# Optimization experiments

Measured on AMD Instinct MI355X. Metric: run time of the kernel, lower is better.

The kernel has to match this reference:

```python
import math
import jax, jax.numpy as jnp
from jax import lax

D_MODEL = 1024
BATCH = 8
SEQ = 8192
DEPTH = 2

CTX_LEN = 256
GRID_W = 64
QBLOCK = 128
WINDOW = 128
ROPE_THETA = 10000.0
EPS = 1e-6
NEG_INF = -1e30
D_FF = 2816
N_SUBLAYERS = 3
N_BRANCH = 4

HEAD_DIM = 64
GQA_HEADS = 4
GQA_KV_HEADS = 2
MLA_HEADS = 4
MLA_Q_RANK = 256
MLA_KV_RANK = 128
MLA_NOPE = 64
MLA_ROPE = 32
MLA_V = 64
DIFF_HEADS = 4
DIFF_QK = 32
DIFF_V = 2 * DIFF_QK
SWA_HEADS = 4
SWA_KV_HEADS = 2
BRANCH_W = 256

GQA_COLS = (GQA_HEADS + 2 * GQA_KV_HEADS) * HEAD_DIM
MLA_COLS = MLA_Q_RANK + MLA_KV_RANK + MLA_ROPE
DIFF_COLS = DIFF_HEADS * (4 * DIFF_QK + DIFF_V)
SWA_COLS = (SWA_HEADS + 2 * SWA_KV_HEADS) * HEAD_DIM
GATE_COLS = N_BRANCH * D_MODEL
IN_SPLITS = [GQA_COLS, GQA_COLS + MLA_COLS, GQA_COLS + MLA_COLS + DIFF_COLS,
             GQA_COLS + MLA_COLS + DIFF_COLS + SWA_COLS]
IN_COLS = IN_SPLITS[-1] + GATE_COLS

GQA_SCALE = HEAD_DIM ** -0.5
MLA_SCALE = (MLA_NOPE + MLA_ROPE) ** -0.5
DIFF_SCALE = DIFF_QK ** -0.5


def rms_norm(x, g):
    xf = x.astype(jnp.float32)
    y = xf * lax.rsqrt(jnp.mean(xf * xf, axis=-1, keepdims=True) + EPS)
    return (y * g.astype(jnp.float32)).astype(x.dtype)


def adaln(x, g, shift, scale):
    return rms_norm(x, g) * (1 + scale[:, None, :]) + shift[:, None, :]


def swiglu(x, w_gate, w_up, w_down):
    return (jax.nn.silu(x @ w_gate) * (x @ w_up)) @ w_down


def ffn_half(x, mod_s, g_pre, g_post, w_gate, w_up, w_down):
    u = adaln(x, g_pre, mod_s[:, 0], mod_s[:, 1])
    return x + 0.5 * mod_s[:, 2][:, None, :] * rms_norm(swiglu(u, w_gate, w_up, w_down), g_post)


def axial_rope_tables(n_tokens, rot_dim):
    rows = n_tokens // GRID_W
    row = jnp.repeat(jnp.arange(rows, dtype=jnp.float32), GRID_W)
    col = jnp.tile(jnp.arange(GRID_W, dtype=jnp.float32), rows)
    half = rot_dim // 2
    inv_freq = ROPE_THETA ** (-jnp.arange(0, half, 2, dtype=jnp.float32) / half)
    ang_r = row[:, None] * inv_freq[None, :]
    ang_c = col[:, None] * inv_freq[None, :]
    return (jnp.cos(ang_r), jnp.sin(ang_r), jnp.cos(ang_c), jnp.sin(ang_c))


def _rotate(x, cos, sin):
    n = x.shape[-1] // 2
    x1, x2 = x[..., :n], x[..., n:]
    cos, sin = cos[:, None, :], sin[:, None, :]
    return jnp.concatenate([x1 * cos - x2 * sin, x2 * cos + x1 * sin], axis=-1)


def apply_axial_rope(x, rope):
    if rope is None:
        return x
    cos_r, sin_r, cos_c, sin_c = rope
    h = x.shape[-1] // 2
    out = jnp.concatenate([_rotate(x[..., :h], cos_r, sin_r), _rotate(x[..., h:], cos_c, sin_c)], axis=-1)
    return out.astype(x.dtype)


def q_heads(q, n_kv):
    B, T, H, d = q.shape
    return q.reshape(B, T, n_kv, H // n_kv, d).transpose(0, 2, 3, 1, 4)


def kv_heads(k):
    return k.transpose(0, 2, 1, 3)


def merge_heads(o):
    B, K, G, T, d = o.shape
    return o.transpose(0, 3, 1, 2, 4).reshape(B, T, K * G * d)


def gqa_proj(h, n_heads, n_kv, rope, q_gain=None, k_gain=None):
    B, T, _ = h.shape
    q, k, v = jnp.split(h, [n_heads * HEAD_DIM, (n_heads + n_kv) * HEAD_DIM], axis=-1)
    q = q.reshape(B, T, n_heads, HEAD_DIM)
    k = k.reshape(B, T, n_kv, HEAD_DIM)
    v = v.reshape(B, T, n_kv, HEAD_DIM)
    if q_gain is not None:
        q = rms_norm(q, q_gain)
        k = rms_norm(k, k_gain)
    q = apply_axial_rope(q, rope)
    k = apply_axial_rope(k, rope)
    return q_heads(q, n_kv), kv_heads(k), kv_heads(v)


def mla_proj(h, q_gain, kv_gain, w_uq, w_ukv, rope):
    B, T, _ = h.shape
    c_q, c_kv, k_pe = jnp.split(h, [MLA_Q_RANK, MLA_Q_RANK + MLA_KV_RANK], axis=-1)
    q = (rms_norm(c_q, q_gain) @ w_uq).reshape(B, T, MLA_HEADS, MLA_NOPE + MLA_ROPE)
    kv = (rms_norm(c_kv, kv_gain) @ w_ukv).reshape(B, T, MLA_HEADS, MLA_NOPE + MLA_V)
    q_nope, q_pe = q[..., :MLA_NOPE], q[..., MLA_NOPE:]
    k_nope, v = kv[..., :MLA_NOPE], kv[..., MLA_NOPE:]
    q_pe = apply_axial_rope(q_pe, rope)
    k_pe = apply_axial_rope(k_pe[:, :, None, :], rope)
    q = jnp.concatenate([q_nope, q_pe], axis=-1)
    k = jnp.concatenate([k_nope, jnp.broadcast_to(k_pe, (B, T, MLA_HEADS, MLA_ROPE))], axis=-1)
    return q_heads(q, MLA_HEADS), kv_heads(k), kv_heads(v)


def diff_proj(h, rope):
    B, T, _ = h.shape
    q, k, v = jnp.split(h, [2 * DIFF_HEADS * DIFF_QK, 4 * DIFF_HEADS * DIFF_QK], axis=-1)
    q = apply_axial_rope(q.reshape(B, T, 2 * DIFF_HEADS, DIFF_QK), rope).reshape(B, T, DIFF_HEADS, 2, DIFF_QK)
    k = apply_axial_rope(k.reshape(B, T, 2 * DIFF_HEADS, DIFF_QK), rope).reshape(B, T, DIFF_HEADS, 2, DIFF_QK)
    v = v.reshape(B, T, DIFF_HEADS, DIFF_V)
    return (q_heads(q[..., 0, :], DIFF_HEADS), q_heads(q[..., 1, :], DIFF_HEADS),
            kv_heads(k[..., 0, :]), kv_heads(k[..., 1, :]), kv_heads(v))


def sweep_query_blocks(block_fn, *qs):
    S = qs[0].shape[-2]
    nb = S // QBLOCK

    def split(a):
        return jnp.moveaxis(a.reshape(a.shape[:-2] + (nb, QBLOCK, a.shape[-1])), -3, 0)

    out = lax.map(lambda xs: block_fn(xs[0], *xs[1]), (jnp.arange(nb), tuple(split(a) for a in qs)))
    out = jnp.moveaxis(out, 0, -3)
    return out.reshape(out.shape[:-3] + (S, out.shape[-1]))


def _scores(q, k, scale):
    return jnp.einsum('bkgqd,bktd->bkgqt', q, k, preferred_element_type=jnp.float32) * scale


def _weigh(p, v):
    return jnp.einsum('bkgqt,bktd->bkgqd', p.astype(v.dtype), v)


def _sink_column(sink, s):
    return jnp.broadcast_to(sink.astype(jnp.float32)[None, :, :, None, None], s.shape[:-1] + (1,))


def dense_attention(q, k, v, scale, sink=None):
    def block(b, qb):
        s = _scores(qb, k, scale)
        if sink is None:
            return _weigh(jax.nn.softmax(s, axis=-1), v)
        p = jax.nn.softmax(jnp.concatenate([s, _sink_column(sink, s)], axis=-1), axis=-1)[..., :-1]
        return _weigh(p, v)
    return sweep_query_blocks(block, q)


def diff_attention(q1, q2, k1, k2, v, lam, scale):
    def block(b, q1b, q2b):
        p = (jax.nn.softmax(_scores(q1b, k1, scale), axis=-1)
             - lam * jax.nn.softmax(_scores(q2b, k2, scale), axis=-1))
        return _weigh(p, v)
    return sweep_query_blocks(block, q1, q2)


def window_attention(q, k, v, k_ctx, v_ctx, sink, scale):
    S = q.shape[-2]
    pad = ((0, 0), (0, 0), (QBLOCK, QBLOCK), (0, 0))
    k_pad, v_pad = jnp.pad(k, pad), jnp.pad(v, pad)
    qi = jnp.arange(QBLOCK)[:, None]
    kj = jnp.arange(3 * QBLOCK)[None, :]
    band = jnp.abs(kj - qi - QBLOCK) <= WINDOW

    def block(b, qb):
        kb = lax.dynamic_slice_in_dim(k_pad, b * QBLOCK, 3 * QBLOCK, axis=2)
        vb = lax.dynamic_slice_in_dim(v_pad, b * QBLOCK, 3 * QBLOCK, axis=2)
        j = (b - 1) * QBLOCK + kj
        allowed = band & (j >= 0) & (j < S)
        s_lat = jnp.where(allowed, _scores(qb, kb, scale), NEG_INF)
        s_ctx = _scores(qb, k_ctx, scale)
        s = jnp.concatenate([s_ctx, s_lat, _sink_column(sink, s_lat)], axis=-1)
        p = jax.nn.softmax(s, axis=-1)[..., :-1]
        return _weigh(p, jnp.concatenate([v_ctx, vb], axis=2))
    return sweep_query_blocks(block, q)


def diff_finish(o, gain, lam_init):
    return merge_heads(rms_norm(o, gain) * (1 - lam_init))


def diff_lambda_init(layer):
    return 0.8 - 0.6 * math.exp(-0.3 * layer)


def merge_branches(h_gate, outs, w_branch, w_out):
    g = jax.nn.sigmoid(h_gate.reshape(h_gate.shape[:-1] + (N_BRANCH, D_MODEL)))
    y = g[..., 0, :] * (outs[0] @ w_branch[0])
    for i in range(1, N_BRANCH):
        y = y + g[..., i, :] * (outs[i] @ w_branch[i])
    return y @ w_out


def token_mixers(u, u_c, w_in, gqa_q_norm, gqa_k_norm, mla_q_norm, mla_kv_norm, mla_w_uq, mla_w_ukv,
                 diff_lambda, diff_subln, swa_sink, w_branch, w_out, lam_init, ropes, need_ctx):
    h = jnp.split(u @ w_in, IN_SPLITS, axis=-1)
    hc = jnp.split(u_c @ w_in, IN_SPLITS, axis=-1)
    sink = swa_sink.reshape(SWA_KV_HEADS, SWA_HEADS // SWA_KV_HEADS)
    lf = diff_lambda.astype(jnp.float32)
    lam = jnp.exp(jnp.sum(lf[0] * lf[1])) - jnp.exp(jnp.sum(lf[2] * lf[3])) + lam_init

    def cat(a_ctx, a_lat):
        return jnp.concatenate([a_ctx, a_lat], axis=2)

    qa, ka, va = gqa_proj(h[0], GQA_HEADS, GQA_KV_HEADS, ropes[HEAD_DIM], gqa_q_norm, gqa_k_norm)
    qa_c, ka_c, va_c = gqa_proj(hc[0], GQA_HEADS, GQA_KV_HEADS, None, gqa_q_norm, gqa_k_norm)
    qm, km, vm = mla_proj(h[1], mla_q_norm, mla_kv_norm, mla_w_uq, mla_w_ukv, ropes[MLA_ROPE])
    qm_c, km_c, vm_c = mla_proj(hc[1], mla_q_norm, mla_kv_norm, mla_w_uq, mla_w_ukv, None)
    q1, q2, k1, k2, vd = diff_proj(h[2], ropes[DIFF_QK])
    q1_c, q2_c, k1_c, k2_c, vd_c = diff_proj(hc[2], None)
    qs, ks, vs = gqa_proj(h[3], SWA_HEADS, SWA_KV_HEADS, ropes[HEAD_DIM])
    qs_c, ks_c, vs_c = gqa_proj(hc[3], SWA_HEADS, SWA_KV_HEADS, None)

    outs = [merge_heads(dense_attention(qa, cat(ka_c, ka), cat(va_c, va), GQA_SCALE)),
            merge_heads(dense_attention(qm, cat(km_c, km), cat(vm_c, vm), MLA_SCALE)),
            diff_finish(diff_attention(q1, q2, cat(k1_c, k1), cat(k2_c, k2), cat(vd_c, vd), lam, DIFF_SCALE),
                        diff_subln, lam_init),
            merge_heads(window_attention(qs, ks, vs, ks_c, vs_c, sink, GQA_SCALE))]
    y = merge_branches(h[4], outs, w_branch, w_out)
    if not need_ctx:
        return y, None
    outs_c = [merge_heads(dense_attention(qa_c, ka_c, va_c, GQA_SCALE)),
              merge_heads(dense_attention(qm_c, km_c, vm_c, MLA_SCALE)),
              diff_finish(diff_attention(q1_c, q2_c, k1_c, k2_c, vd_c, lam, DIFF_SCALE), diff_subln, lam_init),
              merge_heads(dense_attention(qs_c, ks_c, vs_c, GQA_SCALE, sink))]
    return y, merge_branches(hc[4], outs_c, w_branch, w_out)

# ... rest of the reference not shown
```

## Files before the change

### kernel.hip

```cpp
#include <hip/hip_runtime.h>
#include <hip/hip_cooperative_groups.h>
#include <cstdio>
#include <cstdint>
namespace cg = cooperative_groups;

#define LAS __attribute__((address_space(3)))
typedef unsigned short bf16_t;
typedef short bf16x8 __attribute__((ext_vector_type(8)));
typedef short s16x4 __attribute__((ext_vector_type(4)));
typedef float f32x4 __attribute__((ext_vector_type(4)));
typedef float f32x16 __attribute__((ext_vector_type(16)));
typedef unsigned u32x4 __attribute__((ext_vector_type(4)));
typedef unsigned u32x2 __attribute__((ext_vector_type(2)));

constexpr int DM = 1024, NB = 8, SEQ = 8192, CTX = 256, RPB = SEQ + CTX, R = NB * RPB, DFF = 2816;
constexpr int NHIN = 2304, INCOLS = 6304, GATE0 = 2208;
constexpr int MODW = 9216;
constexpr float EPS = 1e-6f;
constexpr float LOG2E = 1.4426950408889634f;
constexpr float QS_GQA = 0.125f * LOG2E, QS_MLA = 0.10206207261596577f * LOG2E, QS_DIFF = 0.17677669529663687f * LOG2E;

constexpr size_t MiB = 1u << 20;
constexpr size_t WS_MOD = 0;
constexpr size_t WS_XC = 2 * MiB;
constexpr size_t WS_W = 10 * MiB;
constexpr size_t W_GU = 0, W_GU_SZ = (size_t)5632 * 1024 * 2;
constexpr size_t W_D = W_GU + 2 * W_GU_SZ, W_D_SZ = (size_t)1024 * 2816 * 2;
constexpr size_t W_IN = W_D + 2 * W_D_SZ, W_IN_SZ = (size_t)NHIN * 1024 * 2;
constexpr size_t W_G = W_IN + W_IN_SZ, W_G_SZ = (size_t)4096 * 1024 * 2;
constexpr size_t W_BR = W_G + W_G_SZ;
constexpr size_t W_OUT = W_BR + W_G_SZ, W_OUT_SZ = (size_t)1024 * 1024 * 2;
constexpr size_t W_MLA = W_OUT + W_OUT_SZ, W_MLA_SZ = (size_t)1024 * 384 * 2;
constexpr size_t W_LAYER = W_MLA + W_MLA_SZ;
static_assert(WS_W + 2 * W_LAYER <= 124 * MiB, "weights");
constexpr size_t ROWBUF = (size_t)R * 1024 * 2;
constexpr size_t WS_U = 124 * MiB;
constexpr size_t WS_Y = WS_U + ROWBUF;
constexpr size_t WS_BIG = WS_Y + ROWBUF;
constexpr size_t WS_OUTS = WS_BIG + (size_t)R * NHIN * 2;
constexpr size_t WS_VT = WS_OUTS + ROWBUF;
constexpr size_t WS_GSCR = WS_VT + (size_t)NB * 768 * RPB * 2;
constexpr size_t WS_END = WS_GSCR + 256 * 131072;
static_assert(WS_END <= 1024 * MiB, "ws");
static_assert(WS_BIG + (size_t)R * DFF * 2 <= WS_END, "H");

constexpr int LDS_BYTES = 147456;

__device__ __forceinline__ unsigned f2bf(float f) { unsigned u = __builtin_bit_cast(unsigned, f); return (u + 0x7fffu + ((u >> 16) & 1u)) >> 16; }
__device__ __forceinline__ unsigned pk2(float lo, float hi) { return f2bf(lo) | (f2bf(hi) << 16); }
__device__ __forceinline__ float bf2f(unsigned short h) { return __builtin_bit_cast(float, (unsigned)h << 16); }
__device__ __forceinline__ float bflo(unsigned w) { return __builtin_bit_cast(float, w << 16); }
__device__ __forceinline__ float bfhi(unsigned w) { return __builtin_bit_cast(float, w & 0xffff0000u); }
__device__ __forceinline__ float wave_sum(float v) {
#pragma unroll
    for (int o = 1; o < 64; o <<= 1) v += __shfl_xor(v, o);
    return v;
}
__device__ __forceinline__ int ptid() { int t = threadIdx.x; asm volatile("" : "+v"(t)); return t; }
__device__ __forceinline__ float fexp2(float x) { return __builtin_amdgcn_exp2f(x); }
__device__ __forceinline__ float frcp(float x) { return __builtin_amdgcn_rcpf(x); }
__device__ __forceinline__ float sigmoidf_(float x) { return frcp(1.f + fexp2(-x * LOG2E)); }

namespace pg8 {
constexpr int BM = 256, BK = 64, HALF = 128, HTB = HALF * BK * 2, STAGE_BYTES = 8 * HTB, NXCD = 8, WGM = 8;
__device__ __forceinline__ int lds_byte(int r, int c) { const int st = (r >> 4) * 2 + (c >> 5), rr = r & 15, cc = c & 31, ob = rr * 64 + cc * 2; return st * 1024 + (ob ^ (((ob >> 9) & 1) << 5)); }
__device__ __forceinline__ void stage_rc(int b, int& Rr, int& C) { const int st = b / 1024, sb = b % 1024, swz = sb ^ (((sb >> 9) & 1) << 5); Rr = (st >> 1) * 16 + swz / 64; C = (st & 1) * 32 + (swz % 64) / 2; }
__device__ __forceinline__ int perm32(int rho) { const int n = rho >> 4, i = rho & 15; return 8 * (i >> 2) + 4 * n + (i & 3); }

struct Unit { int pm, pn, kind; };
struct Gemm { const bf16_t* A; const bf16_t* Bt; const bf16_t* A2; const bf16_t* Bt2; int lda, ldb, K; };

struct StaticOrder {
    int nM, nN, nwg, G, c, dual;
    __device__ void init(int M, int N, int G_, int c_, int dual_) { nM = M / BM; nN = N / BM; nwg = nM * nN; G = G_; c = c_; dual = dual_; }
    __device__ bool next(int i, Unit& u) const {
        const int ii = dual ? (i >> 1) : i;
        u.kind = dual ? (i & 1) : 0;
        const long L = (long)ii * G + c; if (L >= nwg) return false;
        int wgid = (int)L; { const int q = nwg / NXCD, r = nwg % NXCD, xcd = wgid % NXCD, off = wgid / NXCD; wgid = (xcd < r ? xcd * (q + 1) : r * (q + 1) + (xcd - r) * q) + off; }
        const int nig = WGM * nN, gid = wgid / nig, fm = gid * WGM, gsz = (nM - fm) < WGM ? (nM - fm) : WGM;
        u.pm = fm + ((wgid % nig) % gsz); u.pn = (wgid % nig) / gsz; return true;
    }
};

typedef float f32x2_t __attribute__((ext_vector_type(2))); typedef __bf16 bf16x2_t __attribute__((ext_vector_type(2)));
__device__ __forceinline__ unsigned cvt_pk_bf16(float lo, float hi) { f32x2_t v = {lo, hi}; bf16x2_t b = __builtin_convertvector(v, bf16x2_t); return __builtin_bit_cast(unsigned, b); }

struct Epi {
    int mode; bf16_t* O; int ldc; u32x4* scr;
    __device__ __forceinline__ void operator()(const f32x4 (&acc)[2][2][4][2], const Unit& u, int wr, int wc, int fr, int fq) const {
        const int row0 = u.pm * BM + wr * 64 + fr;
        if (mode == 0) {
            const int col0 = u.pn * BM + wc * 32 + 8 * fq;
#pragma unroll
            for (int ai = 0; ai < 2; ++ai)
#pragma unroll
                for (int m = 0; m < 4; ++m) { bf16_t* rowp = O + (size_t)(row0 + ai * HALF + m * 16) * ldc + col0;
#pragma unroll
                    for (int bj = 0; bj < 2; ++bj) { const f32x4 v0 = acc[ai][bj][m][0], v1 = acc[ai][bj][m][1];
                        u32x4 w; w.x = cvt_pk_bf16(v0[0], v0[1]); w.y = cvt_pk_bf16(v0[2], v0[3]); w.z = cvt_pk_bf16(v1[0], v1[1]); w.w = cvt_pk_bf16(v1[2], v1[3]);
                        *(u32x4*)(rowp + bj * HALF) = w; } }
        } else if (mode == 1) {
            const int col0 = u.pn * HALF + wc * 32 + 8 * fq;
#pragma unroll
            for (int ai = 0; ai < 2; ++ai)
#pragma unroll
                for (int m = 0; m < 4; ++m) { bf16_t* rowp = O + (size_t)(row0 + ai * HALF + m * 16) * ldc + col0;
                    float h[8];
#pragma unroll
                    for (int n = 0; n < 2; ++n)
#pragma unroll
                        for (int e = 0; e < 4; ++e) { const float g = acc[ai][0][m][n][e], up = acc[ai][1][m][n][e]; h[n * 4 + e] = g * sigmoidf_(g) * up; }
                    u32x4 w; w.x = cvt_pk_bf16(h[0], h[1]); w.y = cvt_pk_bf16(h[2], h[3]); w.z = cvt_pk_bf16(h[4], h[5]); w.w = cvt_pk_bf16(h[6], h[7]);
                    *(u32x4*)rowp = w; }
        } else if (mode == 3) {
            const int col0 = u.pn * BM + wc * 32 + 8 * fq;
#pragma unroll
            for (int ai = 0; ai < 2; ++ai)
#pragma unroll
                for (int m = 0; m < 4; ++m) { bf16_t* rowp = O + (size_t)(row0 + ai * HALF + m * 16) * ldc + col0;
#pragma unroll
                    for (int bj = 0; bj < 2; ++bj) { const f32x4 v0 = acc[ai][bj][m][0], v1 = acc[ai][bj][m][1];
                        u32x4 w; w.x = cvt_pk_bf16(sigmoidf_(v0[0]), sigmoidf_(v0[1])); w.y = cvt_pk_bf16(sigmoidf_(v0[2]), sigmoidf_(v0[3]));
                        w.z = cvt_pk_bf16(sigmoidf_(v1[0]), sigmoidf_(v1[1])); w.w = cvt_pk_bf16(sigmoidf_(v1[2]), sigmoidf_(v1[3]));
                        *(u32x4*)(rowp + bj * HALF) = w; } }
        } else {
            const int gcol0 = u.pn * BM + wc * 32 + 8 * fq, col0 = u.pn * 64 + wc * 16 + 4 * fq;
#pragma unroll
            for (int ai = 0; ai < 2; ++ai)
#pragma unroll
                for (int m = 0; m < 4; ++m) { float y0 = 0.f, y1 = 0.f, y2 = 0.f, y3 = 0.f;
                    const bf16_t* gp = (const bf16_t*)scr + (size_t)(row0 + ai * HALF + m * 16) * 4096 + gcol0;
#pragma unroll
                    for (int bj = 0; bj < 2; ++bj) { const u32x4 w = *(const u32x4*)(gp + bj * HALF); const f32x4 v0 = acc[ai][bj][m][0], v1 = acc[ai][bj][m][1];
                        y0 += bflo(w.x) * v0[0] + bflo(w.z) * v1[0]; y1 += bfhi(w.x) * v0[1] + bfhi(w.z) * v1[1];
                        y2 += bflo(w.y) * v0[2] + bflo(w.w) * v1[2]; y3 += bfhi(w.y) * v0[3] + bfhi(w.w) * v1[3]; }
                    u32x2 o; o.x = cvt_pk_bf16(y0, y1); o.y = cvt_pk_bf16(y2, y3);
                    *(u32x2*)(O + (size_t)(row0 + ai * HALF + m * 16) * ldc + col0) = o; }
        }
    }
};

template <bool ZSKIP, class Sched>
__device__ __forceinline__ void gemm_phase(LAS unsigned char* lds, const Gemm g, const Sched& S, const Epi& E) {
    const int tid = ptid(), wid = __builtin_amdgcn_readfirstlane(tid >> 6), lane = tid & 63, wr = wid >> 2, wc = wid & 3, fr = lane & 15, fq = lane >> 4;
    const int K = g.K, nt = K / BK;
    unsigned voffA[2], voffB[2];
#pragma unroll
    for (int i = 0; i < 2; ++i) { int Rr, C; stage_rc(tid * 16 + i * 8192, Rr, C); const int Rb = (Rr & ~31) + perm32(Rr & 31);
        voffA[i] = (unsigned)(Rr * g.lda + C) * 2u; voffB[i] = (unsigned)(Rb * g.ldb + C) * 2u; }
    const size_t kstep = (size_t)(BK * 2);
    const size_t hsA = (size_t)HALF * g.lda * 2, hsB = (size_t)HALF * g.ldb * 2;
    const size_t tsA = 2 * hsA, tsB = 2 * hsB;
    const unsigned ldsw = (unsigned)wid * 1024u;
    const int aoff = lds_byte(wr * 64 + fr, fq * 8), boff = lds_byte(wc * 32 + fr, fq * 8);
#define PG8_SA(b, h) (((b) * 2 + (h)) * HTB)
#define PG8_SB(b, h) ((4 + (b) * 2 + (h)) * HTB)
#define PG8_STAGE(bufoff, gbase, voff) do { _Pragma("unroll") for (int _i = 0; _i < 2; ++_i) \
        __builtin_amdgcn_global_load_lds((const unsigned*)((const char*)(gbase) + (voff)[_i]), (LAS unsigned*)(lds + (bufoff) + ldsw + _i * 8192), 16, 0, 0); } while (0)
#define PG8_LDA(dst, b, h) do { _Pragma("unroll") for (int m = 0; m < 4; ++m) _Pragma("unroll") for (int k = 0; k < 2; ++k) dst[m][k] = *(const LAS bf16x8*)(lds + PG8_SA(b, h) + aoff + m * 2048 + k * 1024); } while (0)
#define PG8_LDB(dst, b, h) do { _Pragma("unroll") for (int n = 0; n < 2; ++n) _Pragma("unroll") for (int k = 0; k < 2; ++k) dst[n][k] = *(const LAS bf16x8*)(lds + PG8_SB(b, h) + boff + n * 2048 + k * 1024); } while (0)
#define PG8_MMA(ai, bj, At, Bt) do { __builtin_amdgcn_s_setprio(1); _Pragma("unroll") for (int m = 0; m < 4; ++m) _Pragma("unroll") for (int n = 0; n < 2; ++n) _Pragma("unroll") for (int k = 0; k < 2; ++k) \
        acc[ai][bj][m][n] = __builtin_amdgcn_mfma_f32_16x16x32_bf16(Bt[n][k], At[m][k], acc[ai][bj][m][n], 0, 0, 0); __builtin_amdgcn_s_setprio(0); } while (0)
#define PG8_MMA1(ai, bj, nn, At, Bt) do { __builtin_amdgcn_s_setprio(1); _Pragma("unroll") for (int m = 0; m < 4; ++m) _Pragma("unroll") for (int k = 0; k < 2; ++k) \
        acc[ai][bj][m][nn] = __builtin_amdgcn_mfma_f32_16x16x32_bf16(Bt[nn][k], At[m][k], acc[ai][bj][m][nn], 0, 0, 0); __builtin_amdgcn_s_setprio(0); } while (0)
#define PG8_MMAZ(ai, At) do { if (zbr == 0) PG8_MMA1(ai, 0, 0, At, B0); else if (zbr == 1) PG8_MMA1(ai, 0, 1, At, B0); else if (zbr == 2) PG8_MMA1(ai, 1, 0, At, B1); else PG8_MMA1(ai, 1, 1, At, B1); } while (0)
#define PG8_MM2(ai, At) do { if constexpr (ZSKIP) PG8_MMAZ(ai, At); else { PG8_MMA(ai, 0, At, B0); PG8_MMA(ai, 1, At, B1); } } while (0)
#define PG8_WAIT_V(n) asm volatile("s_waitcnt vmcnt(" #n ")" ::: "memory")
#define PG8_WAIT_L(n) asm volatile("s_waitcnt lgkmcnt(" #n ")" ::: "memory")
#define PG8_BAR __builtin_amdgcn_s_barrier()
#define PG8_SCHED __builtin_amdgcn_sched_barrier(0)
#define PG8_UA(u) ((const char*)((u).kind ? g.A2 : g.A) + (size_t)(u).pm * tsA)
#define PG8_UB(u) ((const char*)((u).kind ? g.Bt2 : g.Bt) + (size_t)(u).pn * tsB)
    Unit cur, nxt; int ui = 0;
    if (!S.next(0, cur)) return;
    f32x4 acc[2][2][4][2];
#pragma unroll
    for (int a = 0; a < 2; ++a)
#pragma unroll
        for (int b = 0; b < 2; ++b)
#pragma unroll
            for (int m = 0; m < 4; ++m)
#pragma unroll
                for (int n = 0; n < 2; ++n) acc[a][b][m][n] = (f32x4){0.f, 0.f, 0.f, 0.f};
    bf16x8 At[4][2], B0[2][2], B1[2][2];
    const char* cA = PG8_UA(cur); const char* cB = PG8_UB(cur);
    {
        PG8_STAGE(PG8_SB(0, 0), cB, voffB); PG8_STAGE(PG8_SB(0, 1), cB + hsB, voffB); PG8_STAGE(PG8_SA(0, 0), cA, voffA); PG8_STAGE(PG8_SA(0, 1), cA + hsA, voffA);
        if (wr == 1) PG8_BAR;
        PG8_WAIT_V(2); PG8_BAR;
        PG8_STAGE(PG8_SB(1, 0), cB + kstep, voffB); PG8_STAGE(PG8_SA(1, 0), cA + kstep, voffA); PG8_STAGE(PG8_SB(1, 1), cB + hsB + kstep, voffB);
        PG8_WAIT_V(6); PG8_BAR;
    }
    for (;;) {
        const bool has_next = S.next(ui + 1, nxt);
        const char* nA = has_next ? PG8_UA(nxt) : cA; const char* nB = has_next ? PG8_UB(nxt) : cB;
        for (int t = 0; t < nt; t += 2) {
            const bool last = (t == nt - 2); const int zbr = t >> 2;
            const char* a1 = cA + (size_t)(t + 1) * kstep;
// ... 273 lines not shown
    const int vdv = tid >> 3, vseg = tid & 7;
    u32x4 kr0 = (u32x4){}, kr1 = (u32x4){}, vr = (u32x4){}, kn0 = (u32x4){}, kn1 = (u32x4){}, vn = (u32x4){};
    auto kaddr = [&](int key, int c) -> const bf16_t* { return (DQK == 96 && c >= 8) ? s.K2 + (size_t)key * s.ldk2 + (c - 8) * 8 : s.K1 + (size_t)key * s.ldk1 + c * 8; };
#define AT_TILE(i) ((i) < 4 ? (i) : lo - 4 + (i))
#define AT_GLOAD(K0, K1, V, i) do { const int key0_ = AT_TILE(i) * 64; \
        if (kv0) K0 = *(const u32x4*)kaddr(key0_ + kkey0, kc0); if (kv1) K1 = *(const u32x4*)kaddr(key0_ + kkey1, kc1); \
        V = *(const u32x4*)(s.VT + (size_t)vdv * RPB + key0_ + vseg * 8); } while (0)
#define AT_LSTORE(K0, K1, V, buf) do { if (kv0) *(LAS u32x4*)(lds + AT_K0 + (buf) * AT_KBUF + kkey0 * KSTR + kc0 * 16) = K0; \
        if (kv1) *(LAS u32x4*)(lds + AT_K0 + (buf) * AT_KBUF + kkey1 * KSTR + kc1 * 16) = K1; \
        *(LAS u32x4*)(lds + AT_V0 + (buf) * AT_VBUF + vdv * AT_VSTR + vseg * 16) = V; } while (0)
#define MX3(a, b, c) __builtin_fmaxf(__builtin_fmaxf((a), (b)), (c))
    AT_GLOAD(kr0, kr1, vr, 0); AT_LSTORE(kr0, kr1, vr, 0);
    if (NT > 1) AT_GLOAD(kr0, kr1, vr, 1);
    __syncthreads();
    for (int i = 0; i < NT; ++i) {
        const int buf = i & 1;
        if (i + 2 < NT) AT_GLOAD(kn0, kn1, vn, i + 2);
        const LAS unsigned char* kb = lds + AT_K0 + buf * AT_KBUF + r32 * KSTR + hi * 16;
        f32x16 s0, s1;
#pragma unroll
        for (int ks = 0; ks < NKS; ++ks) {
            const bf16x8 a0 = *(const LAS bf16x8*)(kb + ks * 32), a1 = *(const LAS bf16x8*)(kb + 32 * KSTR + ks * 32);
            if (ks == 0) { s0 = __builtin_amdgcn_mfma_f32_32x32x16_bf16(a0, qf[0], negm, 0, 0, 0); s1 = __builtin_amdgcn_mfma_f32_32x32x16_bf16(a1, qf[0], negm, 0, 0, 0); }
            else { s0 = __builtin_amdgcn_mfma_f32_32x32x16_bf16(a0, qf[ks], s0, 0, 0, 0); s1 = __builtin_amdgcn_mfma_f32_32x32x16_bf16(a1, qf[ks], s1, 0, 0, 0); }
        }
        if (WIN && i >= 4) {
            const int jb = AT_TILE(i) * 64 - CTX + 4 * hi, qi = q0lat + wid * 32 + r32;
#pragma unroll
            for (int r = 0; r < 16; ++r) { const int j = jb + (r & 3) + 8 * (r >> 2); const int d0 = qi - j, d1 = qi - (j + 32);
                if (d0 > 128 || d0 < -128) s0[r] = -1e30f; if (d1 > 128 || d1 < -128) s1[r] = -1e30f; }
        }
        float ra = MX3(s0[0], s0[1], s1[0]), rb = MX3(s0[2], s0[3], s1[1]); ra = MX3(ra, s1[2], s1[3]);
#pragma unroll
        for (int r = 4; r < 16; r += 4) { ra = MX3(ra, s0[r], s0[r + 1]); rb = MX3(rb, s0[r + 2], s0[r + 3]); ra = MX3(ra, s1[r], s1[r + 1]); rb = MX3(rb, s1[r + 2], s1[r + 3]); }
        float rm = __builtin_fmaxf(ra, rb);
        rm = __builtin_fmaxf(rm, __shfl_xor(rm, 32));
        if (i == 0 || __any(rm > 8.f)) {
            const float dl = (i == 0) ? rm : __builtin_fmaxf(rm, 0.f);
            mhat += dl;
#pragma unroll
            for (int r = 0; r < 16; ++r) { s0[r] -= dl; s1[r] -= dl; }
#pragma unroll
            for (int r = 0; r < 16; ++r) negm[r] = -mhat;
            asm volatile("" : "+v"(negm));
            if (i != 0) {
                const float f = fexp2(-dl);
                lsum *= f;
                if (hi == 0) wsf[r32] = f;
#pragma unroll
                for (int r = 0; r < 16; ++r) { const float fr_ = wsf[crow(r, hi)]; o[0][r] *= fr_; o[1][r] *= fr_; }
            }
        }
        float ps = 0.f, ps2 = 0.f;
#pragma unroll
        for (int r = 0; r < 16; ++r) { s0[r] = fexp2(s0[r]); s1[r] = fexp2(s1[r]); ps += s0[r]; ps2 += s1[r]; }
        lsum += ps + ps2;
        bf16x8 pa[4];
#pragma unroll
        for (int kk = 0; kk < 4; ++kk) {
            u32x4 w;
            if (kk < 2) { w.x = pg8::cvt_pk_bf16(s0[8 * kk + 0], s0[8 * kk + 1]); w.y = pg8::cvt_pk_bf16(s0[8 * kk + 2], s0[8 * kk + 3]); w.z = pg8::cvt_pk_bf16(s0[8 * kk + 4], s0[8 * kk + 5]); w.w = pg8::cvt_pk_bf16(s0[8 * kk + 6], s0[8 * kk + 7]); }
            else { const int k2 = kk - 2; w.x = pg8::cvt_pk_bf16(s1[8 * k2 + 0], s1[8 * k2 + 1]); w.y = pg8::cvt_pk_bf16(s1[8 * k2 + 2], s1[8 * k2 + 3]); w.z = pg8::cvt_pk_bf16(s1[8 * k2 + 4], s1[8 * k2 + 5]); w.w = pg8::cvt_pk_bf16(s1[8 * k2 + 6], s1[8 * k2 + 7]); }
            pa[kk] = __builtin_bit_cast(bf16x8, w);
        }
        const LAS unsigned char* vb = lds + AT_V0 + buf * AT_VBUF + r32 * AT_VSTR + hi * 8;
#pragma unroll
        for (int dvb = 0; dvb < 2; ++dvb)
#pragma unroll
            for (int kk = 0; kk < 4; ++kk) {
                const u32x2 lo_ = *(const LAS u32x2*)(vb + dvb * 32 * AT_VSTR + kk * 32), hi_ = *(const LAS u32x2*)(vb + dvb * 32 * AT_VSTR + kk * 32 + 16);
                const bf16x8 bv = __builtin_bit_cast(bf16x8, (u32x4){lo_.x, lo_.y, hi_.x, hi_.y});
                o[dvb] = __builtin_amdgcn_mfma_f32_32x32x16_bf16(pa[kk], bv, o[dvb], 0, 0, 0);
            }
        if (i + 1 < NT) AT_LSTORE(kr0, kr1, vr, buf ^ 1);
        __syncthreads();
        kr0 = kn0; kr1 = kn1; vr = vn;
    }
    float lt = lsum + __shfl_xor(lsum, 32);
    if (has_sink) lt += fexp2(sink_l2 - mhat);
    if (hi == 0) wsf[r32] = frcp(lt);
#pragma unroll
    for (int r = 0; r < 16; ++r) { const float fr_ = wsf[crow(r, hi)]; o[0][r] *= fr_; o[1][r] *= fr_; }
#undef AT_TILE
#undef AT_GLOAD
#undef AT_LSTORE
#undef MX3
}

__device__ __forceinline__ void attn_store(bf16_t* O, int row0, int col0, const f32x16 (&o)[2]) {
    const int tid_ = ptid(); const int lane = tid_ & 63, r32 = lane & 31, hi = lane >> 5, wid = tid_ >> 6;
#pragma unroll
    for (int dvb = 0; dvb < 2; ++dvb)
#pragma unroll
        for (int r = 0; r < 16; ++r) O[(size_t)(row0 + wid * 32 + crow(r, hi)) * 1024 + col0 + dvb * 32 + r32] = (bf16_t)f2bf(o[dvb][r]);
}

__device__ __forceinline__ void attn_unit(CArgs& a, int l, int branch, int b, int h, int qb, float lam, float lam_init, LAS unsigned char* lds) {
    const bf16_t* HIN = (const bf16_t*)(a.ws + WS_BIG) + (size_t)b * RPB * NHIN; const bf16_t* MUP = (const bf16_t*)(a.ws + WS_Y) + (size_t)b * RPB * 1024;
    const bf16_t* VT = (const bf16_t*)(a.ws + WS_VT) + (size_t)b * 768 * RPB; bf16_t* OUTS = (bf16_t*)(a.ws + WS_OUTS);
    const bool cq = qb < 0; const int qrow = cq ? 0 : CTX + 256 * qb;
    const int NTd = cq ? 4 : 132;
    const int orow0 = b * RPB + qrow;
    f32x16 o[2];
    AttnSrc s;
    if (branch == 0) {
        s.Q = HIN + (size_t)qrow * NHIN + 64 * h; s.ldq = NHIN; s.K1 = HIN + 256 + 64 * (h >> 1); s.ldk1 = NHIN; s.K2 = nullptr; s.ldk2 = 0; s.VT = VT + (size_t)(0 + 64 * (h >> 1)) * RPB;
        attn_pass<64, false>(s, NTd, 4, 0, 0.f, false, lds, o);
        attn_store(OUTS, orow0, 0 + 64 * h, o);
    } else if (branch == 1) {
        s.Q = MUP + (size_t)qrow * 1024 + 96 * h; s.ldq = 1024; s.K1 = MUP + 384 + 128 * h; s.ldk1 = 1024; s.K2 = MUP + 896; s.ldk2 = 1024; s.VT = VT + (size_t)(128 + 64 * h) * RPB;
        attn_pass<96, false>(s, NTd, 4, 0, 0.f, false, lds, o);
        attn_store(OUTS, orow0, 256 + 64 * h, o);
    } else if (branch == 2) {
        f32x16 o2[2];
        s.Q = HIN + (size_t)qrow * NHIN + 928 + 64 * h; s.ldq = NHIN; s.K1 = HIN + 1184 + 64 * h; s.ldk1 = NHIN; s.K2 = nullptr; s.ldk2 = 0; s.VT = VT + (size_t)(384 + 64 * h) * RPB;
        attn_pass<32, false>(s, NTd, 4, 0, 0.f, false, lds, o);
        s.Q += 32; s.K1 += 32;
        attn_pass<32, false>(s, NTd, 4, 0, 0.f, false, lds, o2);
        const int lane = ptid() & 63, r32 = lane & 31;
        const float g0 = a.dsub[l * 64 + r32] * (1.f - lam_init), g1 = a.dsub[l * 64 + 32 + r32] * (1.f - lam_init);
#pragma unroll
        for (int r = 0; r < 16; ++r) { const float x0 = o[0][r] - lam * o2[0][r], x1 = o[1][r] - lam * o2[1][r];
            float ss = x0 * x0 + x1 * x1;
#pragma unroll
            for (int m = 1; m < 32; m <<= 1) ss += __shfl_xor(ss, m);
            const float rs = __builtin_amdgcn_rsqf(ss * (1.f / 64.f) + EPS);
            o[0][r] = x0 * rs * g0; o[1][r] = x1 * rs * g1; }
        attn_store(OUTS, orow0, 512 + 64 * h, o);
    } else {
        s.Q = HIN + (size_t)qrow * NHIN + 1696 + 64 * h; s.ldq = NHIN; s.K1 = HIN + 1952 + 64 * (h >> 1); s.ldk1 = NHIN; s.K2 = nullptr; s.ldk2 = 0; s.VT = VT + (size_t)(640 + 64 * (h >> 1)) * RPB;
        const float sk = a.sink[l * 4 + h] * LOG2E;
        if (cq) attn_pass<64, false>(s, 4, 4, 0, sk, true, lds, o);
        else { const int q0 = 256 * qb; const int lo = 4 + (q0 >= 128 ? q0 - 128 : 0) / 64, hiT = 4 + ((q0 + 384) < SEQ ? (q0 + 384) : SEQ) / 64;
            attn_pass<64, true>(s, 4 + hiT - lo, lo, q0, sk, true, lds, o); }
        attn_store(OUTS, orow0, 768 + 64 * h, o);
    }
}

__device__ __forceinline__ void attn_phase(CArgs& a, int l, LAS unsigned char* lds) {
    const float lam_init = 0.8f - 0.6f * __expf(-0.3f * (float)l);
    float lam;
    { const float* dl = a.dlam + l * 128; float s1 = 0.f, s2 = 0.f;
        for (int i = 0; i < 32; ++i) { s1 += dl[i] * dl[32 + i]; s2 += dl[64 + i] * dl[96 + i]; }
        lam = __expf(s1) - __expf(s2) + lam_init; }
    const int G = gridDim.x, bx = blockIdx.x;
    const int vcu = (G % 8 == 0) ? (bx % 8) * (G / 8) + bx / 8 : bx;
    for (int ty = 0; ty < 4; ++ty) {
        const int branch = ty == 0 ? 2 : ty == 1 ? 1 : ty == 2 ? 0 : 3;
        for (int idx = vcu; idx < NB * 4 * 32; idx += G) { const int bh = idx >> 5, qb = idx & 31; attn_unit(a, l, branch, bh >> 2, bh & 3, qb, lam, lam_init, lds); }
    }
    for (int idx = vcu; idx < NB * 16; idx += G) attn_unit(a, l, (idx >> 2) & 3, idx >> 4, idx & 3, -1, lam, lam_init, lds);
}

constexpr int NPHASE = 2 + 32;
__global__ void __launch_bounds__(512, 2) fwd_kernel(Args a_) {
    extern __shared__ __attribute__((aligned(16))) unsigned char lds_raw[];
    LAS unsigned char* lds = (LAS unsigned char*)lds_raw;
    cg::grid_group grid = cg::this_grid();
    const int lo = a_.ph_lo, hi = a_.ph_hi < NPHASE ? a_.ph_hi : NPHASE;
    for (int ph = lo; ph < hi; ++ph) {
        CArgs* ap_ = (CArgs*)__builtin_amdgcn_kernarg_segment_ptr(); asm volatile("" : "+s"(ap_) :: "memory"); CArgs& a = *ap_;
        int G = gridDim.x, bx = blockIdx.x; asm volatile("" : "+s"(G), "+s"(bx));
        if (ph == 0) p0_phase(a, lds);
        else if (ph == 1) row_phase(a, 0, true, nullptr, 0, 0.f, (bf16_t*)(a.ws + WS_U), 0, 0);
        else {
            const int l = (ph - 2) / 16, k = (ph - 2) % 16;
            unsigned char* ws = a.ws;
            const unsigned char* wb = ws + WS_W + (size_t)l * W_LAYER;
            bf16_t* U = (bf16_t*)(ws + WS_U); bf16_t* Yb = (bf16_t*)(ws + WS_Y); bf16_t* BIG = (bf16_t*)(ws + WS_BIG);
            if (k == 5) prep_phase(a, l, lds);
#ifndef X_ATTN
            else if (k == 6) attn_phase(a, l, lds);
#endif
            else if (k == 2) row_phase(a, l, l == 0, Yb, 0, 0.5f, U, 1, l);
            else if (k == 12) row_phase(a, l, false, BIG, 1, 1.0f, U, 2, l);
            else if (k == 15) row_phase(a, l, false, Yb, 2, 0.5f, l == 0 ? U : nullptr, 0, l + 1);
            else {
                pg8::Gemm g; pg8::Epi E; int N; int dual = 0; int Mrows = R;
                g.A2 = nullptr; g.Bt2 = nullptr; E.scr = nullptr;
                if (k == 0 || k == 13) { const int s = k == 13; g.A = U; g.Bt = (const bf16_t*)(wb + W_GU + s * W_GU_SZ); g.lda = 1024; g.ldb = 1024; g.K = 1024; N = 5632; E.mode = 1; E.O = BIG; E.ldc = DFF; }
                else if (k == 1 || k == 14) { const int s = k == 14; g.A = BIG; g.Bt = (const bf16_t*)(wb + W_D + s * W_D_SZ); g.lda = DFF; g.ldb = DFF; g.K = DFF; N = 1024; E.mode = 0; E.O = Yb; E.ldc = 1024; }
                else if (k == 3) { g.A = U; g.Bt = (const bf16_t*)(wb + W_IN); g.lda = 1024; g.ldb = 1024; g.K = 1024; N = NHIN; E.mode = 0; E.O = BIG; E.ldc = NHIN; }
                else if (k == 4) { g.A = BIG + 512; g.Bt = (const bf16_t*)(wb + W_MLA); g.lda = NHIN; g.ldb = 384; g.K = 384; N = 1024; E.mode = 0; E.O = Yb; E.ldc = 1024; }
                else if (k == 7 || k == 9) { const size_t ro = (size_t)(k == 9) * 32768 * 1024; Mrows = (k == 9) ? R - 32768 : 32768;
                    g.A = U + ro; g.Bt = (const bf16_t*)(wb + W_G); g.lda = 1024; g.ldb = 1024; g.K = 1024; N = 4096; E.mode = 3; E.O = BIG; E.ldc = 4096; }
                else if (k == 8 || k == 10) { const size_t ro = (size_t)(k == 10) * 32768 * 1024; Mrows = (k == 10) ? R - 32768 : 32768;
                    g.A = (const bf16_t*)(ws + WS_OUTS) + ro; g.Bt = (const bf16_t*)(wb + W_BR); g.lda = 1024; g.ldb = 1024; g.K = 1024; N = 4096; E.mode = 4; E.O = Yb + ro; E.ldc = 1024; E.scr = (u32x4*)BIG; }
                else { g.A = Yb; g.Bt = (const bf16_t*)(wb + W_OUT); g.lda = 1024; g.ldb = 1024; g.K = 1024; N = 1024; E.mode = 0; E.O = BIG; E.ldc = 1024; }
                pg8::StaticOrder S; S.init(Mrows, N, G, bx, dual);
                if (k == 8 || k == 10) pg8::gemm_phase<true>(lds, g, S, E); else pg8::gemm_phase<false>(lds, g, S, E);
            }
        }
        if (ph + 1 < hi) {
            asm volatile("s_waitcnt vmcnt(0) lgkmcnt(0)" ::: "memory");
            __syncthreads();
            if (ptid() < 64) { __builtin_amdgcn_fence(__ATOMIC_RELEASE, "agent"); asm volatile("s_waitcnt vmcnt(0)" ::: "memory"); }
            grid.sync();
            __builtin_amdgcn_fence(__ATOMIC_ACQUIRE, "agent");
            asm volatile("s_waitcnt vmcnt(0)" ::: "memory");
        }
    }
}

extern "C" void kernel_launch(void* const* d_in, const int* in_sizes, int n_in, void* d_out, int out_size, void* d_ws, size_t ws_size, hipStream_t stream) {
    static int grid = 0;
    if (grid == 0) {
        int dev = 0, cus = 0;
        if (hipGetDevice(&dev) != hipSuccess || hipDeviceGetAttribute(&cus, hipDeviceAttributeMultiprocessorCount, dev) != hipSuccess) { grid = -1; return; }
        if (hipFuncSetAttribute((const void*)fwd_kernel, hipFuncAttributeMaxDynamicSharedMemorySize, LDS_BYTES) != hipSuccess) { fprintf(stderr, "hipFuncSetAttribute failed\n"); grid = -1; return; }
        int per_cu = 0;
        if (hipOccupancyMaxActiveBlocksPerMultiprocessor(&per_cu, (const void*)fwd_kernel, 512, LDS_BYTES) != hipSuccess || per_cu < 1) fprintf(stderr, "occupancy query: %d\n", per_cu);
        (void)hipGetLastError();
        grid = cus;
        if (ws_size < WS_END) { fprintf(stderr, "workspace too small\n"); grid = -1; return; }
    }
    if (grid < 0) return;
    Args a{};
    const float** p = (const float**)&a;
    for (int i = 0; i < 23; ++i) p[i] = (const float*)d_in[i];
    a.out = (float*)d_out; a.ws = (unsigned char*)d_ws; a.ph_lo = 0; a.ph_hi = 1000;
    void* args[] = {&a};
    hipError_t e = hipLaunchCooperativeKernel((const void*)fwd_kernel, dim3(grid), dim3(512), args, LDS_BYTES, stream);
    if (e != hipSuccess) fprintf(stderr, "cooperative launch failed: %s\n", hipGetErrorString(e));
}
```

Before: 17.18 ms.

## Replace cooperative grid.sync with hierarchical per-XCD atomic barrier

Measured after the change: 16.65 ms. -3.1%, faster.

```diff
diff --git a/kernel.hip b/kernel.hip
--- a/kernel.hip
+++ b/kernel.hip
@@ -45,6 +45,8 @@
 static_assert(WS_BIG + (size_t)R * DFF * 2 <= WS_END, "H");
 
 constexpr int LDS_BYTES = 147456;
+constexpr size_t WS_BAR = 1 * MiB;
+constexpr int LDS_BARST = 147456 - 64;
 
 __device__ __forceinline__ unsigned f2bf(float f) { unsigned u = __builtin_bit_cast(unsigned, f); return (u + 0x7fffu + ((u >> 16) & 1u)) >> 16; }
 __device__ __forceinline__ unsigned pk2(float lo, float hi) { return f2bf(lo) | (f2bf(hi) << 16); }
@@ -624,12 +626,85 @@
     for (int idx = vcu; idx < NB * 16; idx += G) attn_unit(a, l, (idx >> 2) & 3, idx >> 4, idx & 3, -1, lam, lam_init, lds);
 }
 
+#define GAS __attribute__((address_space(1)))
+#define XB_TMO      128
+#define XB_XCNT(j)  (256  + 64 * (j))
+#define XB_XSUB(j)  (1280 + 64 * (j))
+#define XB_XGEN(j)  (2304 + 64 * (j))
+#define XB_TOP      3328
+#define XB_TOPGEN   3392
+#define XCD_BAR_WORDS 3456
+#define XB_SPIN_CAP (1u << 18)
+
+__device__ __forceinline__ unsigned xb_ld(unsigned* p)              { return __hip_atomic_load(p, __ATOMIC_RELAXED, __HIP_MEMORY_SCOPE_AGENT); }
+__device__ __forceinline__ unsigned xb_add(unsigned* p, unsigned v) { return __hip_atomic_fetch_add(p, v, __ATOMIC_RELAXED, __HIP_MEMORY_SCOPE_AGENT); }
+__device__ __forceinline__ unsigned xb_xcc_id() { return (unsigned)__builtin_amdgcn_s_getreg((3 << 11) | 20) & 0xFu; }
+#define XB_SPIN(cond, bar) do { unsigned _sp = 0; while (cond) { __builtin_amdgcn_s_sleep(1); \
+    if ((++_sp & 255u) == 0u) { if (xb_ld(&(bar)[XB_TMO])) break; if (_sp > XB_SPIN_CAP) { atomicAdd(&(bar)[XB_TMO], 1u); break; } } } } while (0)
+
+struct XcdBarrier {
+    unsigned* bar; unsigned x;
+    volatile LAS unsigned* st;
+};
+
+__device__ __forceinline__ XcdBarrier xcd_barrier_post(unsigned* bar, volatile LAS unsigned* st) {
+    XcdBarrier b; b.bar = bar; b.x = xb_xcc_id(); b.st = st;
+    if (threadIdx.x == 0) (void)xb_add(&bar[XB_XCNT(b.x)], 1u);
+    return b;
+}
+__device__ __forceinline__ void xcd_barrier_complete(unsigned* bar, unsigned x, unsigned& nloc, unsigned& nx) {
+    const unsigned G = gridDim.x * gridDim.y * gridDim.z;
+    unsigned sum, cnt, mine, sp = 0u;
+    for (;;) {
+        sum = 0u; cnt = 0u; mine = 0u;
+#pragma unroll
+        for (unsigned j = 0; j < 16; ++j) { const unsigned c = xb_ld(&bar[XB_XCNT(j)]); sum += c; cnt += (c > 0u) ? 1u : 0u; mine = (j == x) ? c : mine; }
+        if (sum == G) break;
+        __builtin_amdgcn_s_sleep(1);
+        if ((++sp & 255u) == 0u) { if (xb_ld(&bar[XB_TMO])) break; if (sp > XB_SPIN_CAP) { atomicAdd(&bar[XB_TMO], 1u); break; } }
+    }
+    nloc = mine > 0u ? mine : 1u; nx = cnt > 0u ? cnt : 1u;
+}
+
+__device__ __forceinline__ void xcd_barrier(const XcdBarrier& b) {
+    asm volatile("s_waitcnt vmcnt(0)" ::: "memory");
+    __syncthreads();
+    if (threadIdx.x == 0) {
+        unsigned* bar = b.bar;
+        __builtin_amdgcn_s_waitcnt(0);
+        unsigned nloc = b.st[0], nx = b.st[1];
+        if (nloc == 0u) { xcd_barrier_complete(bar, b.x, nloc, nx); b.st[0] = nloc; b.st[1] = nx; }
+        const unsigned old = xb_add(&bar[XB_XSUB(b.x)], 1u);
+        const unsigned gen = old / nloc;
+        if (old + 1u == (gen + 1u) * nloc) {
+            __builtin_amdgcn_fence(__ATOMIC_RELEASE, "agent");
+            asm volatile("s_waitcnt vmcnt(0)" ::: "memory");
+            const unsigned og = xb_add(&bar[XB_TOP], 1u);
+            const unsigned tg = og / nx;
+            if (og + 1u == (tg + 1u) * nx) xb_add(&bar[XB_TOPGEN], 1u);
+            else XB_SPIN(xb_ld(&bar[XB_TOPGEN]) == tg, bar);
+            __builtin_amdgcn_fence(__ATOMIC_ACQUIRE, "agent");
+            xb_add(&bar[XB_XGEN(b.x)], 1u);
+            asm volatile("s_waitcnt vmcnt(0)" ::: "memory");
+        } else {
+            XB_SPIN(xb_ld(&bar[XB_XGEN(b.x)]) == gen, bar);
+            __builtin_amdgcn_fence(__ATOMIC_ACQUIRE, "agent");
+            asm volatile("s_waitcnt vmcnt(0)" ::: "memory");
+        }
+    }
+    __syncthreads();
+}
+
+
 constexpr int NPHASE = 2 + 32;
 __global__ void __launch_bounds__(512, 2) fwd_kernel(Args a_) {
     extern __shared__ __attribute__((aligned(16))) unsigned char lds_raw[];
     LAS unsigned char* lds = (LAS unsigned char*)lds_raw;
     cg::grid_group grid = cg::this_grid();
     const int lo = a_.ph_lo, hi = a_.ph_hi < NPHASE ? a_.ph_hi : NPHASE;
+    { volatile LAS unsigned* st0 = (volatile LAS unsigned*)(lds + LDS_BARST); if (threadIdx.x < 2) st0[threadIdx.x] = 0u; }
+    __syncthreads();
+    { XcdBarrier b0 = xcd_barrier_post((unsigned*)(a_.ws + WS_BAR), (volatile LAS unsigned*)(lds + LDS_BARST)); (void)b0; }
     for (int ph = lo; ph < hi; ++ph) {
         CArgs* ap_ = (CArgs*)__builtin_amdgcn_kernarg_segment_ptr(); asm volatile("" : "+s"(ap_) :: "memory"); CArgs& a = *ap_;
         int G = gridDim.x, bx = blockIdx.x; asm volatile("" : "+s"(G), "+s"(bx));
@@ -664,12 +739,19 @@
             }
         }
         if (ph + 1 < hi) {
-            asm volatile("s_waitcnt vmcnt(0) lgkmcnt(0)" ::: "memory");
-            __syncthreads();
-            if (ptid() < 64) { __builtin_amdgcn_fence(__ATOMIC_RELEASE, "agent"); asm volatile("s_waitcnt vmcnt(0)" ::: "memory"); }
-            grid.sync();
-            __builtin_amdgcn_fence(__ATOMIC_ACQUIRE, "agent");
-            asm volatile("s_waitcnt vmcnt(0)" ::: "memory");
+            if (ph == lo) {
+                asm volatile("s_waitcnt vmcnt(0) lgkmcnt(0)" ::: "memory");
+                __syncthreads();
+                if (ptid() < 64) { __builtin_amdgcn_fence(__ATOMIC_RELEASE, "agent"); asm volatile("s_waitcnt vmcnt(0)" ::: "memory"); }
+                grid.sync();
+                __builtin_amdgcn_fence(__ATOMIC_ACQUIRE, "agent");
+                asm volatile("s_waitcnt vmcnt(0)" ::: "memory");
+            } else {
+                XcdBarrier bar; bar.bar = (unsigned*)(a.ws + WS_BAR); bar.x = xb_xcc_id(); bar.st = (volatile LAS unsigned*)(lds + LDS_BARST);
+                xcd_barrier(bar);
+                __builtin_amdgcn_fence(__ATOMIC_ACQUIRE, "agent");
+                asm volatile("s_waitcnt vmcnt(0)" ::: "memory");
+            }
         }
     }
 }
@@ -687,6 +769,7 @@
         if (ws_size < WS_END) { fprintf(stderr, "workspace too small\n"); grid = -1; return; }
     }
     if (grid < 0) return;
+    if (hipMemsetAsync((char*)d_ws + WS_BAR, 0, 16384, stream) != hipSuccess) { fprintf(stderr, "memset failed\n"); return; }
     Args a{};
     const float** p = (const float**)&a;
     for (int i = 0; i < 23; ++i) p[i] = (const float*)d_in[i];
```
